# Kernel tuning notes

Hardware: AMD Instinct MI355X
Metric: run time of the kernel (lower is better)

Reference implementation:

```python
import functools
import jax, jax.numpy as jnp
from jax import lax

D_MODEL = 1024
BATCH = 4
SEQ = 4096
DEPTH = 1
DEC_BATCH = 128
DEC_SEQ = 4
PAST_LEN = 2048

HEAD_DIM = 64
WINDOWS = (128, 512, 2048)
DILATIONS = (1, 4, 16)
N_GROUPS = 3
HEADS_PER_GROUP = 4
N_HEADS = N_GROUPS * HEADS_PER_GROUP
ATTN_WIDTH = N_HEADS * HEAD_DIM
ATTN_OUT_WIDTH = HEADS_PER_GROUP * HEAD_DIM
ATTN_SCALE = HEAD_DIM ** -0.5
ROT_DIM = HEAD_DIM // 4
ROPE_THETA = 500000.0
CONV_CH = D_MODEL // 2
CONV_WIDTH = 31
D_FF = 256 * ((8 * D_MODEL // 3 + 255) // 256)
NORM_EPS = 1e-6
IN_SPLITS = (CONV_CH, 2 * CONV_CH, 2 * CONV_CH + ATTN_WIDTH, 2 * CONV_CH + 2 * ATTN_WIDTH, 2 * CONV_CH + 3 * ATTN_WIDTH)
IN_WIDTH = 2 * CONV_CH + 3 * ATTN_WIDTH + 2 * D_MODEL


def rmsnorm(x, g):
    xf = x.astype(jnp.float32)
    y = xf * lax.rsqrt(jnp.mean(xf * xf, axis=-1, keepdims=True) + NORM_EPS)
    return (y * g.astype(jnp.float32)).astype(x.dtype)


def swiglu_ffn(x, w_in, w_out):
    gate, up = jnp.split(x @ w_in, 2, axis=-1)
    return (jax.nn.silu(gate) * up) @ w_out


def rotary(x, pos):
    half = ROT_DIM // 2
    inv = jnp.float32(ROPE_THETA) ** (-jnp.arange(half, dtype=jnp.float32) * (2.0 / ROT_DIM))
    ang = pos.astype(jnp.float32)[:, None] * inv[None, :]
    cos = jnp.cos(ang)[:, None, :]
    sin = jnp.sin(ang)[:, None, :]
    xf = x.astype(jnp.float32)
    x1 = xf[..., :half]
    x2 = xf[..., half:ROT_DIM]
    out = jnp.concatenate([x1 * cos - x2 * sin, x2 * cos + x1 * sin, xf[..., ROT_DIM:]], axis=-1)
    return out.astype(x.dtype)


def mix_project(h, pos, w_in, b_gate, q_norm, k_norm):
    u_a, u_b, q, k, v, gates = jnp.split(h @ w_in, list(IN_SPLITS), axis=-1)
    u = u_a * jax.nn.sigmoid(u_b)
    shp = h.shape[:-1] + (N_HEADS, HEAD_DIM)
    q = rotary(rmsnorm(q.reshape(shp), q_norm), pos)
    k = rotary(rmsnorm(k.reshape(shp), k_norm), pos)
    v = v.reshape(shp)
    gates = jax.nn.sigmoid((gates + b_gate).astype(jnp.float32)).astype(h.dtype)
    return u, q, k, v, gates


def conv_branch(conv_in, conv_w, conv_b, ln_g, ln_b, w_conv_out):
    y = lax.conv_general_dilated(conv_in, conv_w[:, None, :], window_strides=(1,), padding="VALID",
                                 dimension_numbers=("NWC", "WIO", "NWC"), feature_group_count=CONV_CH) + conv_b
    yf = y.astype(jnp.float32)
    mu = jnp.mean(yf, axis=-1, keepdims=True)
    var = jnp.mean(jnp.square(yf - mu), axis=-1, keepdims=True)
    yn = ((yf - mu) * lax.rsqrt(var + NORM_EPS) * ln_g.astype(jnp.float32) + ln_b.astype(jnp.float32)).astype(y.dtype)
    return jax.nn.silu(yn) @ w_conv_out


def _with_prev_block(xb):
    prev = jnp.concatenate([jnp.zeros_like(xb[:, :1]), xb[:, :-1]], axis=1)
    return jnp.concatenate([prev, xb], axis=2)


def _band_scores(q, k, window, dil):
    b, tp, h, e = q.shape
    blk = window // dil
    nb = tp // window
    qb = q.reshape(b, nb, blk, dil, h, e)
    kb = _with_prev_block(k.reshape(b, nb, blk, dil, h, e))
    s = jnp.einsum("bnidhe,bnjdhe->bnidhj", qb, kb).astype(jnp.float32) * ATTN_SCALE
    i = jnp.arange(blk)[:, None]
    j = jnp.arange(2 * blk)[None, :]
    n = jnp.arange(nb)[:, None, None]
    rel = i + blk - j
    valid = (rel >= 0) & (rel <= blk) & (n * blk + j - blk >= 0)
    s = jnp.where(valid[None, :, :, None, None, :], s, -jnp.inf)
    return s.reshape(b, tp, h, 2 * blk)


def _band_values(p, v, window, dil):
    b, tp, h, e = v.shape
    blk = window // dil
    nb = tp // window
    vb = _with_prev_block(v.reshape(b, nb, blk, dil, h, e))
    pb = p.reshape(b, nb, blk, dil, h, 2 * blk).astype(v.dtype)
    return jnp.einsum("bnidhj,bnjdhe->bnidhe", pb, vb).reshape(b, tp, h, e)


def dilated_attention_prompt(q, k, v):
    b, t = q.shape[:2]
    w_max = max(WINDOWS)
    tp = -(-t // w_max) * w_max
    pad = ((0, 0), (0, tp - t), (0, 0), (0, 0))
    q, k, v = jnp.pad(q, pad), jnp.pad(k, pad), jnp.pad(v, pad)
    groups = list(zip(WINDOWS, DILATIONS))
    scores = [_band_scores(q[:, :, g * HEADS_PER_GROUP:(g + 1) * HEADS_PER_GROUP],
                           k[:, :, g * HEADS_PER_GROUP:(g + 1) * HEADS_PER_GROUP], w, d)
              for g, (w, d) in enumerate(groups)]
    p = jax.nn.softmax(jnp.concatenate(scores, axis=-1), axis=-1)
    outs = []
    off = 0
    for g, (w, d) in enumerate(groups):
        nk = scores[g].shape[-1]
        outs.append(_band_values(p[..., off:off + nk], v[:, :, g * HEADS_PER_GROUP:(g + 1) * HEADS_PER_GROUP], w, d))
        off += nk
    out = functools.reduce(jnp.add, outs)
    return out[:, :t].reshape(b, t, ATTN_OUT_WIDTH)


def dilated_attention_sample(q, k_full, v_full):
    b, s_len = q.shape[:2]
    scores, vals = [], []
    for g, (w, d) in enumerate(zip(WINDOWS, DILATIONS)):
        kf, vf = k_full[g], v_full[g]
        past = kf.shape[1] - s_len
        nk = w // d + 1
        idx = past + jnp.arange(s_len)[:, None] - d * jnp.arange(nk)[None, :]
        valid = idx >= 0
        idxc = jnp.maximum(idx, 0)
        kg = jnp.take(kf, idxc, axis=1)
        vals.append(jnp.take(vf, idxc, axis=1))
        sc = jnp.einsum("bshe,bsjhe->bshj", q[:, :, g * HEADS_PER_GROUP:(g + 1) * HEADS_PER_GROUP], kg)
        sc = sc.astype(jnp.float32) * ATTN_SCALE
        scores.append(jnp.where(valid[None, :, None, :], sc, -jnp.inf))
    p = jax.nn.softmax(jnp.concatenate(scores, axis=-1), axis=-1)
    outs = []
    off = 0
    for g in range(N_GROUPS):
        nk = scores[g].shape[-1]
        outs.append(jnp.einsum("bshj,bsjhe->bshe", p[..., off:off + nk].astype(vals[g].dtype), vals[g]))
        off += nk
    out = functools.reduce(jnp.add, outs)
    return out.reshape(b, s_len, ATTN_OUT_WIDTH)


def merge_branches(a, b_attn, gates, w_attn_out, w_out):
    g_a, g_b = jnp.split(gates, 2, axis=-1)
    return (g_a * a + g_b * (b_attn @ w_attn_out)) @ w_out


def setup_inputs(seed: int = 0) -> dict:
    key = jax.random.key(seed)
    ks = iter(jax.random.split(key, 40))
    nrm = lambda shape, scale: scale * jax.random.normal(next(ks), shape, jnp.float32)
    gain = lambda shape: 1.0 + nrm(shape, 0.02)
    L = DEPTH
    lens = [min(w, PAST_LEN) for w in WINDOWS]
    cshape = lambda n: (L, DEC_BATCH, n, HEADS_PER_GROUP, HEAD_DIM)
    return {
        "x_prompt": nrm((BATCH, SEQ, D_MODEL), 1.0),
        "x_sample": nrm((DEC_BATCH, DEC_SEQ, D_MODEL), 1.0),
        "cache_k_w128": nrm(cshape(lens[0]), 1.0),
        "cache_v_w128": nrm(cshape(lens[0]), 1.0),
        "cache_k_w512": nrm(cshape(lens[1]), 1.0),
        "cache_v_w512": nrm(cshape(lens[1]), 1.0),
        "cache_k_w2048": nrm(cshape(lens[2]), 1.0),
        "cache_v_w2048": nrm(cshape(lens[2]), 1.0),
        "state_conv": nrm((L, DEC_BATCH, CONV_WIDTH - 1, CONV_CH), 0.5),
        "ffn1_norm": gain((L, D_MODEL)),
        "ffn1_w_in": nrm((L, D_MODEL, 2 * D_FF), D_MODEL ** -0.5),
        "ffn1_w_out": nrm((L, D_FF, D_MODEL), D_FF ** -0.5),
        "mix_norm": gain((L, D_MODEL)),
        "w_in": nrm((L, D_MODEL, IN_WIDTH), D_MODEL ** -0.5),
        "b_gate": nrm((L, 2 * D_MODEL), 0.02),
        "q_norm": gain((L, N_HEADS, HEAD_DIM)),
        "k_norm": gain((L, N_HEADS, HEAD_DIM)),
        "conv_w": nrm((L, CONV_WIDTH, CONV_CH), CONV_WIDTH ** -0.5),
        "conv_b": nrm((L, CONV_CH), 0.02),
        "conv_ln_g": gain((L, CONV_CH)),
        "conv_ln_b": nrm((L, CONV_CH), 0.02),
        "w_conv_out": nrm((L, CONV_CH, D_MODEL), CONV_CH ** -0.5),
        "w_attn_out": nrm((L, ATTN_OUT_WIDTH, D_MODEL), ATTN_OUT_WIDTH ** -0.5),
        "w_out": nrm((L, D_MODEL, D_MODEL), D_MODEL ** -0.5),
        "ffn2_norm": gain((L, D_MODEL)),
        "ffn2_w_in": nrm((L, D_MODEL, 2 * D_FF), D_MODEL ** -0.5),
        "ffn2_w_out": nrm((L, D_FF, D_MODEL), D_FF ** -0.5),
    }


def reference(x_prompt, x_sample, cache_k_w128, cache_v_w128, cache_k_w512, cache_v_w512, cache_k_w2048, cache_v_w2048,
              state_conv, ffn1_norm, ffn1_w_in, ffn1_w_out, mix_norm, w_in, b_gate, q_norm, k_norm, conv_w, conv_b,
              conv_ln_g, conv_ln_b, w_conv_out, w_attn_out, w_out, ffn2_norm, ffn2_w_in, ffn2_w_out):
    t = x_prompt.shape[1]
    s_len = x_sample.shape[1]
    pos_p = jnp.arange(t)
    pos_s = PAST_LEN + jnp.arange(s_len)
    cache_k = (cache_k_w128, cache_k_w512, cache_k_w2048)
    cache_v = (cache_v_w128, cache_v_w512, cache_v_w2048)
    new_k_p = [[] for _ in range(N_GROUPS)]
    new_v_p = [[] for _ in range(N_GROUPS)]
    new_k_s = [[] for _ in range(N_GROUPS)]
    new_v_s = [[] for _ in range(N_GROUPS)]
    new_conv_p, new_conv_s = [], []
    xp, xs = x_prompt, x_sample
    for l in range(DEPTH):
        xp = xp + 0.5 * swiglu_ffn(rmsnorm(xp, ffn1_norm[l]), ffn1_w_in[l], ffn1_w_out[l])
        xs = xs + 0.5 * swiglu_ffn(rmsnorm(xs, ffn1_norm[l]), ffn1_w_in[l], ffn1_w_out[l])
        hp = rmsnorm(xp, mix_norm[l])
        hs = rmsnorm(xs, mix_norm[l])
        up, qp, kp, vp, gp = mix_project(hp, pos_p, w_in[l], b_gate[l], q_norm[l], k_norm[l])
        us, qs, ks, vs, gs = mix_project(hs, pos_s, w_in[l], b_gate[l], q_norm[l], k_norm[l])
        conv_in_p = jnp.concatenate([jnp.zeros((up.shape[0], CONV_WIDTH - 1, CONV_CH), up.dtype), up], axis=1)
        conv_in_s = jnp.concatenate([state_conv[l].astype(us.dtype), us], axis=1)
        a_p = conv_branch(conv_in_p, conv_w[l], conv_b[l], conv_ln_g[l], conv_ln_b[l], w_conv_out[l])
        a_s = conv_branch(conv_in_s, conv_w[l], conv_b[l], conv_ln_g[l], conv_ln_b[l], w_conv_out[l])
        new_conv_p.append(conv_in_p[:, -(CONV_WIDTH - 1):])
        new_conv_s.append(conv_in_s[:, -(CONV_WIDTH - 1):])
        b_p = dilated_attention_prompt(qp, kp, vp)
        k_full, v_full = [], []
        for g, w in enumerate(WINDOWS):
            hsl = slice(g * HEADS_PER_GROUP, (g + 1) * HEADS_PER_GROUP)
            kf = jnp.concatenate([cache_k[g][l].astype(ks.dtype), ks[:, :, hsl]], axis=1)
            vf = jnp.concatenate([cache_v[g][l].astype(vs.dtype), vs[:, :, hsl]], axis=1)
            k_full.append(kf)
            v_full.append(vf)
            keep_p = min(w, t)
            keep_s = min(w, PAST_LEN + s_len)
            new_k_p[g].append(kp[:, t - keep_p:, hsl])
            new_v_p[g].append(vp[:, t - keep_p:, hsl])
            new_k_s[g].append(kf[:, kf.shape[1] - keep_s:])
            new_v_s[g].append(vf[:, vf.shape[1] - keep_s:])
        b_s = dilated_attention_sample(qs, k_full, v_full)
        xp = xp + merge_branches(a_p, b_p, gp, w_attn_out[l], w_out[l])
        xs = xs + merge_branches(a_s, b_s, gs, w_attn_out[l], w_out[l])
        xp = xp + 0.5 * swiglu_ffn(rmsnorm(xp, ffn2_norm[l]), ffn2_w_in[l], ffn2_w_out[l])
        xs = xs + 0.5 * swiglu_ffn(rmsnorm(xs, ffn2_norm[l]), ffn2_w_in[l], ffn2_w_out[l])
    return (xp, xs,
            jnp.stack(new_k_p[0]), jnp.stack(new_v_p[0]), jnp.stack(new_k_p[1]), jnp.stack(new_v_p[1]),
# ... rest of the reference not shown
```

## Files before the change

kernel.hip:

```cpp
#include <hip/hip_runtime.h>
#include <cstdio>
#include <cstdint>
namespace pg8 {
#define PG8_LAS __attribute__((address_space(3)))
typedef unsigned short bf16_t;
typedef short bf16x8 __attribute__((ext_vector_type(8)));
typedef float f32x4 __attribute__((ext_vector_type(4)));
typedef unsigned u32x4 __attribute__((ext_vector_type(4)));
constexpr int BM = 256, BK = 64, HALF = 128, HTB = HALF * BK * 2  , STAGE_BYTES = 8 * HTB, NXCD = 8, WGM = 8;

__host__ __device__ __forceinline__ int lds_byte(int r, int c) { const int st = (r >> 4) * 2 + (c >> 5), rr = r & 15, cc = c & 31, ob = rr * 64 + cc * 2; return st * 1024 + (ob ^ (((ob >> 9) & 1) << 5)); }
__host__ __device__ __forceinline__ void stage_rc(int b, int& R, int& C) { const int st = b / 1024, sb = b % 1024, swz = sb ^ (((sb >> 9) & 1) << 5); R = (st >> 1) * 16 + swz / 64; C = (st & 1) * 32 + (swz % 64) / 2; }
__host__ __device__ __forceinline__ int perm32(int rho) { const int n = rho >> 4, i = rho & 15; return 8 * (i >> 2) + 4 * n + (i & 3); }

struct Unit { int pm, pn; };
struct Gemm { const bf16_t* A; const bf16_t* Bt; int M, N, K; };

struct StaticOrder {
    int nM, nN, nwg, G, c;
    __host__ __device__ void init(int M, int N, int G_, int c_) { nM = M / BM; nN = N / BM; nwg = nM * nN; G = G_; c = c_; }
    __host__ __device__ bool next(int i, Unit& u) const {
        const long L = (long)i * G + c; if (L >= nwg) return false;
        int wgid = (int)L; { const int q = nwg / NXCD, r = nwg % NXCD, xcd = wgid % NXCD, off = wgid / NXCD; wgid = (xcd < r ? xcd * (q + 1) : r * (q + 1) + (xcd - r) * q) + off; }
        const int nig = WGM * nN, gid = wgid / nig, fm = gid * WGM, gsz = (nM - fm) < WGM ? (nM - fm) : WGM;
// ... 280 lines not shown
        PG8_STAGE(PG8_SB(0, 0), cB, voffB); PG8_STAGE(PG8_SB(0, 1), cB + hstep, voffB); PG8_STAGE(PG8_SA(0, 0), cA, voffA); PG8_STAGE(PG8_SA(0, 1), cA + hstep, voffA);
        if (wr == 1) PG8_BAR;
        PG8_WAIT_V(2); PG8_BAR;
        PG8_STAGE(PG8_SB(1, 0), cB + kstep, voffB); PG8_STAGE(PG8_SA(1, 0), cA + kstep, voffA); PG8_STAGE(PG8_SB(1, 1), cB + hstep + kstep, voffB);
        PG8_WAIT_V(6); PG8_BAR;
    } else {
        PG8_STAGE(PG8_SB(0, 0), cB, voffB); PG8_STAGE(PG8_SA(0, 0), cA, voffA); PG8_STAGE(PG8_SB(0, 1), cB + hstep, voffB); PG8_STAGE(PG8_SA(0, 1), cA + hstep, voffA);
        if (wr == 1) PG8_BAR;
        PG8_WAIT_V(4); PG8_BAR;
        PG8_STAGE(PG8_SB(1, 0), cB + kstep, voffB); PG8_STAGE(PG8_SA(1, 0), cA + kstep, voffA); PG8_STAGE(PG8_SB(1, 1), cB + hstep + kstep, voffB);
        PG8_WAIT_V(6); PG8_BAR;
    }
    for (;;) {
        const bool has_next = S.next(ui + 1, nxt);
        const char* nA = has_next ? (const char*)g.A + (size_t)nxt.pm * tstep : cA; const char* nB = has_next ? (const char*)g.Bt + (size_t)nxt.pn * tstep : cB;
        for (int t = 0; t < nt; t += 2) {
            const bool last = (t == nt - 2);
            const char* a1 = cA + (size_t)(t + 1) * kstep;
            const char* a2 = last ? nA : cA + (size_t)(t + 2) * kstep; const char* b2 = last ? nB : cB + (size_t)(t + 2) * kstep;
            const char* a3 = a2 + kstep; const char* b3 = b2 + kstep;
            if (last && has_next) S.a_ready(nxt);
            if constexpr (SP2) {
            PG8_LDB(B0, 0, 0); PG8_LDB(B1, 0, 1); PG8_SCHED; PG8_LDA(At, 0, 0); PG8_STAGE(PG8_SA(1, 1), a1 + hstep, voffA);
            PG8_WAIT_V(8); PG8_WAIT_L(0); PG8_BAR; PG8_MMA(0, 0, At, B0); PG8_MMA(0, 1, At, B1); PG8_BAR; PG8_SCHED;
            PG8_LDA(At, 0, 1); PG8_STAGE(PG8_SB(0, 0), b2, voffB); PG8_STAGE(PG8_SB(0, 1), b2 + hstep, voffB); PG8_STAGE(PG8_SA(0, 0), a2, voffA);
            PG8_WAIT_V(8); PG8_WAIT_L(0); PG8_BAR; PG8_MMA(1, 0, At, B0); PG8_MMA(1, 1, At, B1); PG8_BAR; PG8_SCHED;
            PG8_LDB(B0, 1, 0); PG8_LDB(B1, 1, 1); PG8_SCHED; PG8_LDA(At, 1, 0); PG8_STAGE(PG8_SA(0, 1), a2 + hstep, voffA);
            PG8_WAIT_V(8); PG8_WAIT_L(0); PG8_BAR; PG8_MMA(0, 0, At, B0); PG8_MMA(0, 1, At, B1); PG8_BAR; PG8_SCHED;
            PG8_LDA(At, 1, 1); PG8_STAGE(PG8_SB(1, 0), b3, voffB); PG8_STAGE(PG8_SB(1, 1), b3 + hstep, voffB); PG8_STAGE(PG8_SA(1, 0), a3, voffA);
            PG8_WAIT_V(8); PG8_WAIT_L(0); PG8_BAR; PG8_MMA(1, 0, At, B0); PG8_MMA(1, 1, At, B1); PG8_BAR; PG8_SCHED;
            } else {
            PG8_LDB(B0, 0, 0); PG8_SCHED; PG8_LDA(At, 0, 0); PG8_STAGE(PG8_SA(1, 1), a1 + hstep, voffA);
            PG8_WAIT_L(8); PG8_BAR; PG8_WAIT_L(0); PG8_MMA(0, 0, At, B0); PG8_BAR; PG8_SCHED;
            PG8_LDB(B1, 0, 1); PG8_STAGE(PG8_SB(0, 0), b2, voffB);
            PG8_BAR; PG8_WAIT_L(0); PG8_MMA(0, 1, At, B1); PG8_BAR;
            PG8_LDA(At, 0, 1); PG8_STAGE(PG8_SA(0, 0), a2, voffA);
            PG8_BAR; PG8_WAIT_L(0); PG8_MMA(1, 0, At, B0); PG8_BAR; PG8_SCHED;
            PG8_STAGE(PG8_SB(0, 1), b2 + hstep, voffB);
            PG8_WAIT_V(6); PG8_BAR; PG8_MMA(1, 1, At, B1); PG8_BAR;
            PG8_LDB(B0, 1, 0); PG8_SCHED; PG8_LDA(At, 1, 0); PG8_STAGE(PG8_SA(0, 1), a2 + hstep, voffA);
            PG8_WAIT_L(8); PG8_BAR; PG8_WAIT_L(0); PG8_MMA(0, 0, At, B0); PG8_BAR; PG8_SCHED;
            PG8_LDB(B1, 1, 1); PG8_STAGE(PG8_SB(1, 0), b3, voffB);
            PG8_BAR; PG8_WAIT_L(0); PG8_MMA(0, 1, At, B1); PG8_BAR;
            PG8_LDA(At, 1, 1); PG8_STAGE(PG8_SA(1, 0), a3, voffA);
            PG8_BAR; PG8_WAIT_L(0); PG8_MMA(1, 0, At, B0); PG8_BAR; PG8_SCHED;
            PG8_STAGE(PG8_SB(1, 1), b3 + hstep, voffB);
            PG8_WAIT_V(6); PG8_BAR; PG8_MMA(1, 1, At, B1); PG8_BAR;
            }
        }
        if constexpr (ALIGN_EPI) { if (wr == 0) PG8_BAR; }
        if constexpr (!Epi::AFTER_DRAIN) { E(acc, cur, wr, wc, fr, fq); S.done(cur); }
        if (!has_next) break;
#pragma unroll
        for (int a = 0; a < 2; ++a)
#pragma unroll
            for (int b = 0; b < 2; ++b)
#pragma unroll
                for (int m = 0; m < 4; ++m)
#pragma unroll
                    for (int n = 0; n < 2; ++n) acc[a][b][m][n] = (f32x4){0.f, 0.f, 0.f, 0.f};
        cur = nxt; cA = nA; cB = nB; ++ui;
        if constexpr (ALIGN_EPI) { if (wr == 1) PG8_BAR; }
    }
    PG8_WAIT_V(0);
    if constexpr (!ALIGN_EPI) { if (wr == 0) PG8_BAR; }
    PG8_BAR;
    if constexpr (Epi::AFTER_DRAIN) { E.fused(acc, cur, wr, wc, fr, fq, lds, wid, lane); S.done(cur); }
#undef PG8_SA
#undef PG8_SB
#undef PG8_STAGE
#undef PG8_LDA
#undef PG8_LDB
#undef PG8_MMA
#undef PG8_WAIT_V
#undef PG8_WAIT_L
#undef PG8_BAR
#undef PG8_SCHED
}
}

#ifndef MK_N_LAUNCHES
#define MK_N_LAUNCHES 1
#endif
constexpr int N_PHASES = 12;
constexpr int TP = 16384, TS = 512, T = TP + TS, D = 1024, FF = 2816, NIN = 5376;
#define GAS __attribute__((address_space(1)))
#define LAS __attribute__((address_space(3)))
typedef unsigned short bf16;
typedef float f32x4 __attribute__((ext_vector_type(4)));
typedef float f32x16 __attribute__((ext_vector_type(16)));
typedef short bf16x8 __attribute__((ext_vector_type(8)));
typedef unsigned v4u __attribute__((ext_vector_type(4)));
typedef unsigned v2u __attribute__((ext_vector_type(2)));

constexpr size_t al256(size_t x) { return (x + 255) & ~(size_t)255; }
constexpr size_t WS_BAR = 0, WS_CTL = 16384, WS_BAR_BYTES = 32768;
constexpr size_t WS_RSS0 = WS_BAR_BYTES, WS_RSS1 = WS_RSS0 + al256((size_t)T * 4), WS_RSS2 = WS_RSS1 + al256((size_t)T * 4);
constexpr size_t WS_ROT = WS_RSS2 + al256((size_t)T * 4);
constexpr size_t WS_QKN = WS_ROT + al256((size_t)4100 * 16 * 4);
constexpr size_t WS_W1 = WS_QKN + al256((size_t)1536 * 4);
constexpr size_t WS_W2 = WS_W1 + (size_t)2 * FF * D * 2;
constexpr size_t WS_W3 = WS_W2 + (size_t)D * FF * 2;
constexpr size_t WS_W4A = WS_W3 + (size_t)NIN * D * 2;
constexpr size_t WS_W4B = WS_W4A + (size_t)D * 512 * 2;
constexpr size_t WS_W5 = WS_W4B + (size_t)D * 256 * 2;
constexpr size_t WS_W6 = WS_W5 + (size_t)D * D * 2;
constexpr size_t WS_W7 = WS_W6 + (size_t)2 * FF * D * 2;
constexpr size_t WS_XB = WS_W7 + (size_t)D * FF * 2;
constexpr size_t WS_ACT = WS_XB + (size_t)T * D * 2;
constexpr size_t WS_X1 = WS_ACT + (size_t)T * FF * 2;
constexpr size_t WS_X1B = WS_X1 + (size_t)T * D * 4;
constexpr size_t WS_U = WS_X1B + (size_t)T * D * 2;
constexpr size_t WS_Q = WS_U + (size_t)T * 512 * 2;
constexpr size_t WS_K = WS_Q + (size_t)T * 768 * 2;
constexpr size_t WS_V = WS_K + (size_t)T * 768 * 2;
constexpr size_t WS_G = WS_V + (size_t)T * 768 * 2;
constexpr size_t WS_CONVF = WS_G + (size_t)T * 2048 * 2;
constexpr size_t WS_OG = WS_CONVF + (size_t)T * 512 * 2;
constexpr size_t WS_ML = WS_OG + (size_t)3 * T * 256 * 2;
constexpr size_t WS_BATT = WS_ML + (size_t)3 * T * 8 * 4;
constexpr size_t WS_TMP = WS_BATT + (size_t)T * 256 * 2;
constexpr size_t WS_MIX = WS_TMP + (size_t)T * D * 4;
constexpr size_t WS_X2 = WS_MIX + (size_t)T * D * 2;
constexpr size_t WS_X2B = WS_X2 + (size_t)T * D * 4;
constexpr size_t WS_END = WS_X2B + (size_t)T * D * 2;

constexpr size_t O_CP = 22806528, O_KS0 = 22867968, O_CS = 199028736;

constexpr int LDS_BYTES = 131072 + 1024;

__device__ __forceinline__ unsigned f2bf(float f) { unsigned u = __builtin_bit_cast(unsigned, f); return (u + 0x7fffu + ((u >> 16) & 1u)) >> 16; }
__device__ __forceinline__ unsigned pk2(float lo, float hi) { return f2bf(lo) | (f2bf(hi) << 16); }
__device__ __forceinline__ float bf2f_g(unsigned short h) { return __builtin_bit_cast(float, (unsigned)h << 16); }
__device__ __forceinline__ float bfl(unsigned w) { return __builtin_bit_cast(float, w << 16); }
__device__ __forceinline__ float bfh(unsigned w) { return __builtin_bit_cast(float, w & 0xffff0000u); }
__device__ __forceinline__ float wave_sum(float v) {
#pragma unroll
    for (int o = 1; o < 64; o <<= 1) v += __shfl_xor(v, o);
    return v;
}

struct Args { const float* in[27]; float* out; unsigned char* ws; int ph_lo, ph_hi; };

__device__ __forceinline__ int perm32(int rho) { const int n = rho >> 4, i = rho & 15; return 8 * (i >> 2) + 4 * n + (i & 3); }
template <int MAP> __device__ __forceinline__ int src_col(int nd) {
    if (MAP == 0) return (nd & ~31) + perm32(nd & 31);
    const int pn = nd >> 8, w = nd & 255, bj = w >> 7, rem = w & 127, wc = rem >> 5, slot = rem & 31;
    if (MAP == 1) return bj * FF + pn * 128 + wc * 32 + perm32(slot);
    if (pn < 4) return bj * 512 + pn * 128 + wc * 32 + perm32(slot);
    if (pn < 13) {
        int dim;
        if (pn < 10 && bj == 0) { const int fq = (slot & 15) >> 2, n = slot >> 4, e = slot & 3; dim = fq < 2 ? 4 * fq + 8 * n + e : 8 * fq + 4 * n + e; }
        else dim = 32 * bj + perm32(slot);
        return 1024 + (pn - 4) * 256 + wc * 64 + dim;
    }
    return 3328 + (pn - 13) * 256 + bj * 128 + wc * 32 + perm32(slot);
}
template <int MAP> __device__ __forceinline__ void p0_transpose_item(const float* W, int K, int Ns, int Nd, bf16* WT, const float* gain, LAS float* scr, int item, int lane) {
    const int nblk = Nd / 32, kb = item / nblk, nb = item % nblk, k0 = 64 * kb, n0 = 32 * nb;
    const int sc = src_col<MAP>(n0 + (lane & 31));
    float tv[32];
#pragma unroll
    for (int i = 0; i < 32; ++i) { const int kk = 2 * i + (lane >> 5); tv[i] = __builtin_nontemporal_load(W + (size_t)(k0 + kk) * Ns + sc); }
    if (gain) {
#pragma unroll
        for (int i = 0; i < 32; ++i) tv[i] *= gain[k0 + 2 * i + (lane >> 5)]; }
#pragma unroll
    for (int i = 0; i < 32; ++i) scr[(2 * i + (lane >> 5)) * 33 + (lane & 31)] = tv[i];
    asm volatile("s_waitcnt lgkmcnt(0)" ::: "memory");
    const int c = lane & 7;
#pragma unroll
    for (int j = 0; j < 4; ++j) { const int n = (lane >> 3) + 8 * j; const LAS float* s = scr + (8 * c) * 33 + n;
        v4u o; o.x = pk2(s[0 * 33], s[1 * 33]); o.y = pk2(s[2 * 33], s[3 * 33]); o.z = pk2(s[4 * 33], s[5 * 33]); o.w = pk2(s[6 * 33], s[7 * 33]);
        *(v4u*)(WT + (size_t)(n0 + n) * K + k0 + 8 * c) = o; }
    asm volatile("s_waitcnt lgkmcnt(0)" ::: "memory");
}
constexpr int N_CHUNKS = 5376 + 128;
__device__ __forceinline__ void copy_chunk(const Args& a, int id, int tid) {
    const float* src; float* dst; int nrows;
    if (id < 5376) {
        int g, r;
        if (id < 256) { g = 0; r = id; } else if (id < 1280) { g = 1; r = id - 256; } else { g = 2; r = id - 1280; }
        const int W = 128 << (2 * g), cpb = 1 << (2 * g);
        const int kv = r / (128 * cpb), r2 = r % (128 * cpb), b = r2 / cpb, ch = r2 % cpb, row0 = ch * 128;
        nrows = (W - 4 - row0) < 128 ? (W - 4 - row0) : 128;
        size_t oks = O_KS0; for (int gg = 0; gg < g; ++gg) oks += (size_t)2 * 128 * (128 << (2 * gg)) * 256;
        oks += (size_t)kv * 128 * W * 256;
        src = a.in[2 + 2 * g + kv] + ((size_t)b * W + 4 + row0) * 256; dst = a.out + oks + ((size_t)b * W + row0) * 256;
    } else { const int b = id - 5376; src = a.in[8] + ((size_t)b * 30 + 4) * 512; dst = a.out + O_CS + (size_t)b * 30 * 512; nrows = 52; }
    const int n4 = nrows * 64; const f32x4* s4 = (const f32x4*)src; f32x4* d4 = (f32x4*)dst;
    f32x4 v[16];
#pragma unroll
    for (int k = 0; k < 16; ++k) { const int i = tid + 512 * k; if (i < n4) v[k] = __builtin_nontemporal_load(s4 + i); }
#pragma unroll
    for (int k = 0; k < 16; ++k) { const int i = tid + 512 * k; if (i < n4) __builtin_nontemporal_store(v[k], d4 + i); }
}
__device__ __forceinline__ void filler(const Args& a, unsigned* ctl, int phase, unsigned my_units, unsigned total_units, volatile LAS unsigned* misc, int tid) {
    unsigned* done = ctl + 64 * (1 + phase);
    if (tid == 0) { if (total_units) __hip_atomic_fetch_add(done, my_units, __ATOMIC_RELAXED, __HIP_MEMORY_SCOPE_AGENT);
        unsigned id = N_CHUNKS;
        if (!total_units || __hip_atomic_load(done, __ATOMIC_RELAXED, __HIP_MEMORY_SCOPE_AGENT) < total_units) id = __hip_atomic_fetch_add(ctl, 1u, __ATOMIC_RELAXED, __HIP_MEMORY_SCOPE_AGENT);
        misc[16] = id; }
    __syncthreads();
    unsigned id = misc[16];
    for (int it = 1; id < (unsigned)N_CHUNKS; ++it) {
        unsigned nxt = N_CHUNKS;
        if (tid == 0) { if (!total_units || __hip_atomic_load(done, __ATOMIC_RELAXED, __HIP_MEMORY_SCOPE_AGENT) < total_units) nxt = __hip_atomic_fetch_add(ctl, 1u, __ATOMIC_RELAXED, __HIP_MEMORY_SCOPE_AGENT); }
        copy_chunk(a, (int)id, tid);
        if (tid == 0) misc[16 + (it & 1)] = nxt;
        __syncthreads();
        id = misc[16 + (it & 1)];
    }
}
__device__ __forceinline__ unsigned grab(unsigned* ctr, volatile LAS unsigned* misc, int& it, int tid) {
    if (tid == 0) misc[20 + (it & 1)] = __hip_atomic_fetch_add(ctr, 1u, __ATOMIC_RELAXED, __HIP_MEMORY_SCOPE_AGENT);
    __syncthreads();
    const unsigned v = (unsigned)__builtin_amdgcn_readfirstlane((int)misc[20 + (it & 1)]); ++it; return v;
}
__device__ __forceinline__ unsigned units_of(int nwg, int G, int c) { return (c >= 0 && c < G && c < nwg) ? (unsigned)((nwg - c + G - 1) / G) : 0u; }

__device__ __forceinline__ void p0_prologue(const Args& a, LAS unsigned char* lds, int G, int bid, int tid) {
    const int wave = tid >> 6, lane = tid & 63;
    LAS float* scr = (LAS float*)(lds + wave * 16384);
    const int gw = bid * 8 + wave, NGW = G * 8;
    unsigned char* ws = a.ws;
    constexpr int I_IN = (D / 64) * (2 * FF / 32), I_OUT = (FF / 64) * (D / 32), I_3 = (D / 64) * (NIN / 32), I_4A = (512 / 64) * (D / 32), I_4B = (256 / 64) * (D / 32), I_5 = (D / 64) * (D / 32);
    constexpr int NITEMS = 2 * I_IN + 2 * I_OUT + I_3 + I_4A + I_4B + I_5;
    for (int it = gw; it < NITEMS; it += NGW) {
        int r = it;
        if (r < I_IN) { p0_transpose_item<1>(a.in[10], D, 2 * FF, 2 * FF, (bf16*)(ws + WS_W1), a.in[9], scr, r, lane); continue; } r -= I_IN;
        if (r < I_IN) { p0_transpose_item<1>(a.in[25], D, 2 * FF, 2 * FF, (bf16*)(ws + WS_W6), a.in[24], scr, r, lane); continue; } r -= I_IN;
        if (r < I_OUT) { p0_transpose_item<0>(a.in[11], FF, D, D, (bf16*)(ws + WS_W2), nullptr, scr, r, lane); continue; } r -= I_OUT;
        if (r < I_OUT) { p0_transpose_item<0>(a.in[26], FF, D, D, (bf16*)(ws + WS_W7), nullptr, scr, r, lane); continue; } r -= I_OUT;
        if (r < I_3) { p0_transpose_item<2>(a.in[13], D, NIN, NIN, (bf16*)(ws + WS_W3), a.in[12], scr, r, lane); continue; } r -= I_3;
        if (r < I_4A) { p0_transpose_item<0>(a.in[21], 512, D, D, (bf16*)(ws + WS_W4A), nullptr, scr, r, lane); continue; } r -= I_4A;
        if (r < I_4B) { p0_transpose_item<0>(a.in[22], 256, D, D, (bf16*)(ws + WS_W4B), nullptr, scr, r, lane); continue; } r -= I_4B;
        p0_transpose_item<0>(a.in[23], D, D, D, (bf16*)(ws + WS_W5), nullptr, scr, r, lane);
    }
    float* rss0 = (float*)(ws + WS_RSS0); float* rss1 = (float*)(ws + WS_RSS1); float* rss2 = (float*)(ws + WS_RSS2);
    bf16* XB = (bf16*)(ws + WS_XB);
    for (int m0 = gw; m0 < T; m0 += 2 * NGW) {
        f32x4 v[2][4]; float ssq[2];
#pragma unroll
        for (int u = 0; u < 2; ++u) { const int m = m0 + u * NGW; if (m < T) { const float* xr = (m < TP) ? a.in[0] + (size_t)m * D : a.in[1] + (size_t)(m - TP) * D; const f32x4* x4 = (const f32x4*)xr + lane;
#pragma unroll
            for (int j = 0; j < 4; ++j) v[u][j] = __builtin_nontemporal_load(x4 + 64 * j); } }
#pragma unroll
        for (int u = 0; u < 2; ++u) { const int m = m0 + u * NGW; if (m < T) { float sq = 0.f;
#pragma unroll
            for (int j = 0; j < 4; ++j) sq += (v[u][j][0] * v[u][j][0] + v[u][j][1] * v[u][j][1]) + (v[u][j][2] * v[u][j][2] + v[u][j][3] * v[u][j][3]);
            ssq[u] = wave_sum(sq);
            if (lane == 0) { rss0[m] = ssq[u]; rss1[m] = 0.f; rss2[m] = 0.f; }
            v2u* o8 = (v2u*)(XB + (size_t)m * D) + lane;
#pragma unroll
            for (int j = 0; j < 4; ++j) { v2u w; w.x = pk2(v[u][j][0], v[u][j][1]); w.y = pk2(v[u][j][2], v[u][j][3]); o8[64 * j] = w; } } }
    }
    const size_t gtid = (size_t)bid * 512 + tid, nthr = (size_t)G * 512;
    float* rot = (float*)(ws + WS_ROT);
    for (size_t i = gtid; i < (size_t)4100 * 8; i += nthr) {
        const int p = (int)(i >> 3), f = (int)(i & 7); const int pos = p < 4096 ? p : 2048 + (p - 4096);
        const double inv = exp2(-(double)f * (18.931568569324174 / 8.0));
        const double rev = (double)pos * inv * 0.15915494309189535;
        const double fr = rev - rint(rev);
        const float ang = (float)(fr * 6.283185307179586);
        rot[(size_t)p * 16 + f] = __builtin_amdgcn_cosf((float)fr); rot[(size_t)p * 16 + 8 + f] = __builtin_amdgcn_sinf((float)fr); (void)ang;
    }
    { float* qkn = (float*)(ws + WS_QKN); for (size_t i = gtid; i < 1536; i += nthr) qkn[i] = i < 768 ? a.in[15][i] : a.in[16][i - 768]; }
}

__device__ __forceinline__ int crow(int r, int hi) { return (r & 3) + 8 * (r >> 2) + 4 * hi; }
constexpr int KS_STRIDE = 144, VT_OFF = 384 * KS_STRIDE, VT_STRIDE = 776;
struct AttnU { int b, g, h, d, r, i0, hc; };
__device__ __forceinline__ AttnU attn_decode(int unit) {
    AttnU u; u.b = unit / 192; int rem = unit % 192; u.g = rem / 64; rem %= 64; u.h = rem / 16; const int x = rem % 16;
    const int dsh = 2 * u.g, nblk = 16 >> dsh; u.d = 1 << dsh; u.r = x / nblk; u.i0 = (x % nblk) * 256; u.hc = (4 * u.g + u.h) * 64; return u;
}
__device__ __forceinline__ void attn_load(const AttnU& u, const bf16* Kb, const bf16* Vb, int tid, v4u (&kv)[6], v4u (&vv)[6]) {
#pragma unroll
    for (int k = 0; k < 6; ++k) { const int q = tid + 512 * k, s = q >> 3, c = q & 7, i = u.i0 - 128 + s;
        if (i >= 0) { const size_t off = ((size_t)u.b * 4096 + (size_t)i * u.d + u.r) * 768 + u.hc + 8 * c; kv[k] = *(const v4u*)(Kb + off); vv[k] = *(const v4u*)(Vb + off); }
        else { kv[k] = (v4u){0u, 0u, 0u, 0u}; vv[k] = (v4u){0u, 0u, 0u, 0u}; } }
}
__device__ __forceinline__ void attn_write(LAS unsigned char* lds, int tid, const v4u (&kv)[6], const v4u (&vv)[6]) {
#pragma unroll
    for (int k = 0; k < 6; ++k) { const int q = tid + 512 * k, s = q >> 3, c = q & 7;
        *(LAS v4u*)(lds + s * KS_STRIDE + 16 * c) = kv[k];
#pragma unroll
        for (int e = 0; e < 4; ++e) { const unsigned w = vv[k][e];
            *(LAS unsigned short*)(lds + VT_OFF + (8 * c + 2 * e) * VT_STRIDE + s * 2) = (unsigned short)(w & 0xffffu);
            *(LAS unsigned short*)(lds + VT_OFF + (8 * c + 2 * e + 1) * VT_STRIDE + s * 2) = (unsigned short)(w >> 16); } }
}
__device__ __forceinline__ void attn_qload(const AttnU& u, const bf16* Q, int tid, bf16x8 (&qf)[4]) {
    const int w = tid >> 6, lane = tid & 63, ql = lane & 31, hi = lane >> 5;
    const size_t qrow = (size_t)u.b * 4096 + (size_t)(u.i0 + 32 * w + ql) * u.d + u.r;
// ... 172 lines not shown
#define XB_SPIN(cond, bar) do { unsigned _sp = 0; while (cond) { __builtin_amdgcn_s_sleep(1); \
    if ((++_sp & 255u) == 0u) { if (xb_ld(&(bar)[XB_TMO])) break; if (_sp > XB_SPIN_CAP) { atomicAdd(&(bar)[XB_TMO], 1u); break; } } } } while (0)

struct XcdBarrier {
    unsigned* bar; unsigned x;
    volatile LAS unsigned* st;
};

__device__ __forceinline__ XcdBarrier xcd_barrier_post(unsigned* bar, volatile LAS unsigned* st) {
    XcdBarrier b; b.bar = bar; b.x = xb_xcc_id(); b.st = st;
    if (threadIdx.x == 0) (void)xb_add(&bar[XB_XCNT(b.x)], 1u);
    return b;
}
__device__ __forceinline__ void xcd_barrier_complete(unsigned* bar, unsigned x, unsigned& nloc, unsigned& nx) {
    const unsigned G = gridDim.x * gridDim.y * gridDim.z;
    unsigned sum, cnt, mine, sp = 0u;
    for (;;) {
        sum = 0u; cnt = 0u; mine = 0u;
#pragma unroll
        for (unsigned j = 0; j < 16; ++j) { const unsigned c = xb_ld(&bar[XB_XCNT(j)]); sum += c; cnt += (c > 0u) ? 1u : 0u; mine = (j == x) ? c : mine; }
        if (sum == G) break;
        __builtin_amdgcn_s_sleep(1);
        if ((++sp & 255u) == 0u) { if (xb_ld(&bar[XB_TMO])) break; if (sp > XB_SPIN_CAP) { atomicAdd(&bar[XB_TMO], 1u); break; } }
    }
    nloc = mine > 0u ? mine : 1u; nx = cnt > 0u ? cnt : 1u;
}

__device__ __forceinline__ void xcd_barrier(const XcdBarrier& b) {
    asm volatile("s_waitcnt vmcnt(0)" ::: "memory");
    __syncthreads();
    if (threadIdx.x == 0) {
        unsigned* bar = b.bar;
        __builtin_amdgcn_s_waitcnt(0);
        unsigned nloc = b.st[0], nx = b.st[1];
        if (nloc == 0u) { xcd_barrier_complete(bar, b.x, nloc, nx); b.st[0] = nloc; b.st[1] = nx; }
        const unsigned old = xb_add(&bar[XB_XSUB(b.x)], 1u);
        const unsigned gen = old / nloc;
        if (old + 1u == (gen + 1u) * nloc) {
            __builtin_amdgcn_fence(__ATOMIC_RELEASE, "agent");
            asm volatile("s_waitcnt vmcnt(0)" ::: "memory");
            const unsigned og = xb_add(&bar[XB_TOP], 1u);
            const unsigned tg = og / nx;
            if (og + 1u == (tg + 1u) * nx) xb_add(&bar[XB_TOPGEN], 1u);
            else XB_SPIN(xb_ld(&bar[XB_TOPGEN]) == tg, bar);
            __builtin_amdgcn_fence(__ATOMIC_ACQUIRE, "agent");
            xb_add(&bar[XB_XGEN(b.x)], 1u);
            asm volatile("s_waitcnt vmcnt(0)" ::: "memory");
        } else {
            XB_SPIN(xb_ld(&bar[XB_XGEN(b.x)]) == gen, bar);
            __builtin_amdgcn_fence(__ATOMIC_ACQUIRE, "agent");
            asm volatile("s_waitcnt vmcnt(0)" ::: "memory");
        }
    }
    __syncthreads();
}
__global__ void __launch_bounds__(512, 2) mk_fwd(Args args) {
    extern __shared__ __attribute__((aligned(16))) unsigned char lds_raw[];
    LAS unsigned char* lds = (LAS unsigned char*)lds_raw;
    const int tid = threadIdx.x, G = gridDim.x, bid = blockIdx.x;
    unsigned char* ws = args.ws;
    const int lo = args.ph_lo, hi = args.ph_hi;
#define IN(k) (lo <= (k) && (k) < hi)
#define SEAM(k) do { if (IN(k) && IN((k) + 1)) { xcd_barrier(bar); } } while (0)
    volatile LAS unsigned* MISC = (volatile LAS unsigned*)(lds + 131072);
    if (tid < 64) MISC[tid] = 0u;
    __syncthreads();
    unsigned* fctl = (unsigned*)(ws + WS_CTL);
    XcdBarrier bar; bar.bar = (unsigned*)(ws + WS_BAR); bar.x = 0; bar.st = nullptr;
    if (hi - lo > 1) bar = xcd_barrier_post((unsigned*)(ws + WS_BAR), MISC + 8);
    float* rss0 = (float*)(ws + WS_RSS0); float* rss1 = (float*)(ws + WS_RSS1); float* rss2 = (float*)(ws + WS_RSS2);
    bf16* XB = (bf16*)(ws + WS_XB); bf16* ACT = (bf16*)(ws + WS_ACT); float* X1 = (float*)(ws + WS_X1); bf16* X1B = (bf16*)(ws + WS_X1B);
    bf16* Ub = (bf16*)(ws + WS_U); bf16* Qb = (bf16*)(ws + WS_Q); bf16* Kb = (bf16*)(ws + WS_K); bf16* Vb = (bf16*)(ws + WS_V); bf16* Gb = (bf16*)(ws + WS_G);
    bf16* CONVF = (bf16*)(ws + WS_CONVF); bf16* OG = (bf16*)(ws + WS_OG); float* ML = (float*)(ws + WS_ML); bf16* BATT = (bf16*)(ws + WS_BATT);
    float* TMP = (float*)(ws + WS_TMP); bf16* MIX = (bf16*)(ws + WS_MIX); float* X2 = (float*)(ws + WS_X2); bf16* X2B = (bf16*)(ws + WS_X2B);

    if (IN(0)) { p0_prologue(args, lds, G, bid, tid); }
    SEAM(0);
    const bf16* W1 = (const bf16*)(ws + WS_W1); const bf16* W2 = (const bf16*)(ws + WS_W2); const bf16* W3 = (const bf16*)(ws + WS_W3); const bf16* W4A = (const bf16*)(ws + WS_W4A);
    const bf16* W4B = (const bf16*)(ws + WS_W4B); const bf16* W5 = (const bf16*)(ws + WS_W5); const bf16* W6 = (const bf16*)(ws + WS_W6); const bf16* W7 = (const bf16*)(ws + WS_W7);
#define GEMM(EPI, Aop, Bop, Nn, Kk, nM_, pmoff, Gs, cs, Eobj) do { pg8::Gemm g_{Aop, Bop, T, Nn, Kk}; pg8::SubOrder S_; S_.init(nM_, (Nn) / 256, pmoff, Gs, cs); \
        pg8::gemm_phase<EPI, pg8::SubOrder, true, true>(lds, g_, S_, Eobj); } while (0)
    if (IN(1)) {
        pg8::EpiSwiGLU E{rss0, ACT};
        GEMM(pg8::EpiSwiGLU, XB, W1, 2 * FF, D, 64, 0, G, bid, E);
        GEMM(pg8::EpiSwiGLU, XB, W1, 2 * FF, D, 2, 64, 44, bid - 128, E);
        filler(args, fctl, 1, units_of(64 * 22, G, bid) + units_of(44, 44, bid - 128), 64 * 22 + 44, MISC, tid);
    }
    SEAM(1);
    if (IN(2)) {
        pg8::EpiResid<true> E{args.in[0], args.in[1] - (size_t)TP * D, X1, X1B, rss1, 0.5f};
        GEMM(pg8::EpiResid<true>, ACT, W2, D, FF, 64, 0, G, bid, E);
    }
    SEAM(2);
    if (IN(3)) {
        { pg8::EpiIn E{rss1, Ub, Qb, Gb, args.in[14], (const float*)(ws + WS_QKN), (const float*)(ws + WS_ROT), args.out};
          GEMM(pg8::EpiIn, X1B, W3, NIN, D, 64, 0, G - 8, bid < G - 8 ? bid : -1, E); }
        { pg8::EpiResid<true> E{args.in[0], args.in[1] - (size_t)TP * D, X1, X1B, rss1, 0.5f};
          GEMM(pg8::EpiResid<true>, ACT, W2, D, FF, 2, 64, 8, bid - (G - 8), E); }
        filler(args, fctl, 3, units_of(64 * 21, G - 8, bid < G - 8 ? bid : 1 << 30) + units_of(8, 8, bid - (G - 8)), 64 * 21 + 8, MISC, tid);
    }
    SEAM(3);
    if (IN(4)) {
        { pg8::EpiIn E{rss1, Ub, Qb, Gb, args.in[14], (const float*)(ws + WS_QKN), (const float*)(ws + WS_ROT), args.out};
          GEMM(pg8::EpiIn, X1B, W3, NIN, D, 2, 64, 42, bid, E); }
        int it = 0; unsigned id = grab(fctl + 64 * 20, MISC, it, tid);
        {
            v4u kv[6], vv[6]; AttnU cur = attn_decode(id < 768u ? (int)id : 0);
            if (id < 768u) attn_load(cur, Kb, Vb, tid, kv, vv);
            while (id < 768u) {
                __syncthreads();
                attn_write(lds, tid, kv, vv);
                __syncthreads();
                bf16x8 qf[4]; attn_qload(cur, Qb, tid, qf);
                const unsigned nid = grab(fctl + 64 * 20, MISC, it, tid);
                const AttnU nxt = attn_decode(nid < 768u ? (int)nid : 0);
                if (nid < 768u) attn_load(nxt, Kb, Vb, tid, kv, vv);
                attn_compute(lds, cur, qf, OG, ML, tid);
                cur = nxt; id = nid;
            }
        }
        {   float cw[31];
#pragma unroll
            for (int j = 0; j < 31; ++j) cw[j] = *(const float*)((const char*)args.in[17] + j * 2048 + (unsigned)tid * 4u);
            while (id < 768u + 512u) { conv_unit<32, false>(args, lds, Ub, CONVF, cw, (int)id - 768, tid); id = grab(fctl + 64 * 20, MISC, it, tid); }
        }
    }
    SEAM(4);
    if (IN(5)) {
        combine_groups(OG, ML, BATT, 0, TP, (size_t)bid * 512 + tid, (size_t)G * 512);
        __syncthreads();
        { pg8::EpiGateA E{Gb, TMP}; GEMM(pg8::EpiGateA, CONVF, W4A, D, 512, 64, 0, G, bid, E); }
        int it = 0; int tq = tid; asm volatile("" : "+v"(tq));
        for (;;) { const unsigned id = grab(fctl + 64 * 21, MISC, it, tq); if (id >= 512u) break;
            if (id < 384u) attn_sample_g12(args, lds, Qb, Kb, Vb, OG, ML, (int)(id / 3u), (int)(id % 3u), tq);
            else { float cw[31];
#pragma unroll
                for (int j = 0; j < 31; ++j) cw[j] = *(const float*)((const char*)args.in[17] + j * 2048 + (unsigned)tq * 4u);
                conv_unit<4, true>(args, lds, Ub, CONVF, cw, (int)id - 384, tq); } }
    }
    SEAM(5);
    if (IN(6)) {
        { pg8::EpiGateB E{Gb, TMP, MIX}; GEMM(pg8::EpiGateB, BATT, W4B, D, 256, 64, 0, G, bid, E); }
        combine_groups(OG, ML, BATT, TP, T, (size_t)bid * 512 + tid, (size_t)G * 512);
        __syncthreads();
        { pg8::EpiGateA E{Gb, TMP}; GEMM(pg8::EpiGateA, CONVF, W4A, D, 512, 2, 64, 8, bid, E); }
        filler(args, fctl, 6, 1u + units_of(8, 8, bid), 256 + 8, MISC, tid);
    }
    SEAM(6);
    if (IN(7)) {
        { pg8::EpiResid<true> E{X1, X1, X2, X2B, rss2, 1.0f}; GEMM(pg8::EpiResid<true>, MIX, W5, D, D, 64, 0, G, bid, E); }
        { pg8::EpiGateB E{Gb, TMP, MIX}; GEMM(pg8::EpiGateB, BATT, W4B, D, 256, 2, 64, 8, bid, E); }
        filler(args, fctl, 7, 1u + units_of(8, 8, bid), 256 + 8, MISC, tid);
    }
    SEAM(7);
    if (IN(8)) {
        { pg8::EpiSwiGLU E{rss2, ACT}; GEMM(pg8::EpiSwiGLU, X2B, W6, 2 * FF, D, 64, 0, G - 8, bid < G - 8 ? bid : -1, E); }
        { pg8::EpiResid<true> E{X1, X1, X2, X2B, rss2, 1.0f}; GEMM(pg8::EpiResid<true>, MIX, W5, D, D, 2, 64, 8, bid - (G - 8), E); }
        filler(args, fctl, 8, units_of(64 * 22, G - 8, bid < G - 8 ? bid : 1 << 30) + units_of(8, 8, bid - (G - 8)), 64 * 22 + 8, MISC, tid);
    }
    SEAM(8);
    if (IN(9)) {
        pg8::EpiResid<false> E{X2, X2, args.out, nullptr, nullptr, 0.5f};
        GEMM(pg8::EpiResid<false>, ACT, W7, D, FF, 64, 0, G, bid, E);
    }
    SEAM(9);
    if (IN(10)) {
        { pg8::EpiSwiGLU E{rss2, ACT}; GEMM(pg8::EpiSwiGLU, X2B, W6, 2 * FF, D, 2, 64, 44, bid, E); }
        filler(args, fctl, 10, units_of(44, 44, bid), 44, MISC, tid);
    }
    SEAM(10);
    if (IN(11)) {
        { pg8::EpiResid<false> E{X2, X2, args.out, nullptr, nullptr, 0.5f}; GEMM(pg8::EpiResid<false>, ACT, W7, D, FF, 2, 64, 8, bid, E); }
        filler(args, fctl, 11, 0u, 0u, MISC, tid);
    }
#undef IN
#undef SEAM
}

extern "C" void kernel_launch(void* const* d_in, const int* in_sizes, int n_in, void* d_out, int out_size, void* d_ws, size_t ws_size, hipStream_t stream) {
    static int grid = 0;
    if (grid == 0) {
        int dev = 0, cus = 0, per_cu = 0;
        if (n_in != 27 || ws_size < WS_END) { fprintf(stderr, "kernel_launch: unexpected n_in %d / ws %zu (need %zu)\n", n_in, ws_size, (size_t)WS_END); grid = -1; return; }
        (void)hipGetDevice(&dev);
        (void)hipDeviceGetAttribute(&cus, hipDeviceAttributeMultiprocessorCount, dev);
        if (hipFuncSetAttribute((const void*)mk_fwd, hipFuncAttributeMaxDynamicSharedMemorySize, LDS_BYTES) != hipSuccess) { fprintf(stderr, "kernel_launch: hipFuncSetAttribute failed\n"); grid = -1; return; }
        if (hipOccupancyMaxActiveBlocksPerMultiprocessor(&per_cu, (const void*)mk_fwd, 512, LDS_BYTES) != hipSuccess || per_cu < 1) { fprintf(stderr, "kernel_launch: occupancy query failed (%d)\n", per_cu); per_cu = 1; }
        (void)hipGetLastError();
        grid = cus;
        fprintf(stderr, "kernel_launch: cus %d per_cu %d grid %d\n", cus, per_cu, grid);
    }
    if (grid < 0) return;
    Args a{};
    for (int i = 0; i < 27; ++i) a.in[i] = (const float*)d_in[i];
    a.out = (float*)d_out; a.ws = (unsigned char*)d_ws;
    if (hipMemsetAsync((char*)d_ws + WS_BAR, 0, WS_BAR_BYTES, stream) != hipSuccess) { fprintf(stderr, "kernel_launch: memset failed\n"); return; }
#if MK_N_LAUNCHES == 1
    a.ph_lo = 0; a.ph_hi = N_PHASES;
    hipLaunchKernelGGL(mk_fwd, dim3(grid), dim3(512), LDS_BYTES, stream, a);
#else
    for (int p = 0; p < N_PHASES; ++p) { a.ph_lo = p; a.ph_hi = p + 1; hipLaunchKernelGGL(mk_fwd, dim3(grid), dim3(512), LDS_BYTES, stream, a); }
#endif
}
```

Before: 1.401 ms.

## Fold sample-group FFN2 up-projection into phase 8 and rebalance workgroup splits

```diff
diff --git a/kernel.hip b/kernel.hip
--- a/kernel.hip
+++ b/kernel.hip
@@ -386,7 +386,7 @@
 #ifndef MK_N_LAUNCHES
 #define MK_N_LAUNCHES 1
 #endif
-constexpr int N_PHASES = 12;
+constexpr int N_PHASES = 11;
 constexpr int TP = 16384, TS = 512, T = TP + TS, D = 1024, FF = 2816, NIN = 5376;
 #define GAS __attribute__((address_space(1)))
 #define LAS __attribute__((address_space(3)))
@@ -480,7 +480,8 @@
     asm volatile("s_waitcnt lgkmcnt(0)" ::: "memory");
 }
 constexpr int N_CHUNKS = 5376 + 128;
-__device__ __forceinline__ void copy_chunk(const Args& a, int id, int tid) {
+struct ChunkD { const f32x4* s4; f32x4* d4; int n4; };
+__device__ __forceinline__ ChunkD chunk_desc(const Args& a, int id) {
     const float* src; float* dst; int nrows;
     if (id < 5376) {
         int g, r;
@@ -492,12 +493,15 @@
         oks += (size_t)kv * 128 * W * 256;
         src = a.in[2 + 2 * g + kv] + ((size_t)b * W + 4 + row0) * 256; dst = a.out + oks + ((size_t)b * W + row0) * 256;
     } else { const int b = id - 5376; src = a.in[8] + ((size_t)b * 30 + 4) * 512; dst = a.out + O_CS + (size_t)b * 30 * 512; nrows = 52; }
-    const int n4 = nrows * 64; const f32x4* s4 = (const f32x4*)src; f32x4* d4 = (f32x4*)dst;
-    f32x4 v[16];
-#pragma unroll
-    for (int k = 0; k < 16; ++k) { const int i = tid + 512 * k; if (i < n4) v[k] = __builtin_nontemporal_load(s4 + i); }
-#pragma unroll
-    for (int k = 0; k < 16; ++k) { const int i = tid + 512 * k; if (i < n4) __builtin_nontemporal_store(v[k], d4 + i); }
+    ChunkD d; d.s4 = (const f32x4*)src; d.d4 = (f32x4*)dst; d.n4 = nrows * 64; return d;
+}
+__device__ __forceinline__ void copy_chunk(const Args& a, int id, int tid) {
+    const ChunkD c0 = chunk_desc(a, id);
+    f32x4 v0[16];
+#pragma unroll
+    for (int k = 0; k < 16; ++k) { const int i = tid + 512 * k; if (i < c0.n4) v0[k] = __builtin_nontemporal_load(c0.s4 + i); }
+#pragma unroll
+    for (int k = 0; k < 16; ++k) { const int i = tid + 512 * k; if (i < c0.n4) __builtin_nontemporal_store(v0[k], c0.d4 + i); }
 }
 __device__ __forceinline__ void filler(const Args& a, unsigned* ctl, int phase, unsigned my_units, unsigned total_units, volatile LAS unsigned* misc, int tid) {
     unsigned* done = ctl + 64 * (1 + phase);
@@ -506,14 +510,14 @@
         if (!total_units || __hip_atomic_load(done, __ATOMIC_RELAXED, __HIP_MEMORY_SCOPE_AGENT) < total_units) id = __hip_atomic_fetch_add(ctl, 1u, __ATOMIC_RELAXED, __HIP_MEMORY_SCOPE_AGENT);
         misc[16] = id; }
     __syncthreads();
-    unsigned id = misc[16];
+    unsigned id = (unsigned)__builtin_amdgcn_readfirstlane((int)misc[16]);
     for (int it = 1; id < (unsigned)N_CHUNKS; ++it) {
         unsigned nxt = N_CHUNKS;
         if (tid == 0) { if (!total_units || __hip_atomic_load(done, __ATOMIC_RELAXED, __HIP_MEMORY_SCOPE_AGENT) < total_units) nxt = __hip_atomic_fetch_add(ctl, 1u, __ATOMIC_RELAXED, __HIP_MEMORY_SCOPE_AGENT); }
         copy_chunk(a, (int)id, tid);
         if (tid == 0) misc[16 + (it & 1)] = nxt;
         __syncthreads();
-        id = misc[16 + (it & 1)];
+        id = (unsigned)__builtin_amdgcn_readfirstlane((int)misc[16 + (it & 1)]);
     }
 }
 __device__ __forceinline__ unsigned grab(unsigned* ctr, volatile LAS unsigned* misc, int& it, int tid) {
@@ -852,9 +856,9 @@
         pg8::gemm_phase<EPI, pg8::SubOrder, true, true>(lds, g_, S_, Eobj); } while (0)
     if (IN(1)) {
         pg8::EpiSwiGLU E{rss0, ACT};
-        GEMM(pg8::EpiSwiGLU, XB, W1, 2 * FF, D, 64, 0, G, bid, E);
-        GEMM(pg8::EpiSwiGLU, XB, W1, 2 * FF, D, 2, 64, 44, bid - 128, E);
-        filler(args, fctl, 1, units_of(64 * 22, G, bid) + units_of(44, 44, bid - 128), 64 * 22 + 44, MISC, tid);
+        GEMM(pg8::EpiSwiGLU, XB, W1, 2 * FF, D, 64, 0, G - 12, bid < G - 12 ? bid : -1, E);
+        GEMM(pg8::EpiSwiGLU, XB, W1, 2 * FF, D, 2, 64, 44, bid - 192, E);
+        filler(args, fctl, 1, units_of(64 * 22, G - 12, bid < G - 12 ? bid : -1) + units_of(44, 44, bid - 192), 64 * 22 + 44, MISC, tid);
     }
     SEAM(1);
     if (IN(2)) {
@@ -864,10 +868,10 @@
     SEAM(2);
     if (IN(3)) {
         { pg8::EpiIn E{rss1, Ub, Qb, Gb, args.in[14], (const float*)(ws + WS_QKN), (const float*)(ws + WS_ROT), args.out};
-          GEMM(pg8::EpiIn, X1B, W3, NIN, D, 64, 0, G - 8, bid < G - 8 ? bid : -1, E); }
+          GEMM(pg8::EpiIn, X1B, W3, NIN, D, 64, 0, G - 24, bid < G - 24 ? bid : -1, E); }
         { pg8::EpiResid<true> E{args.in[0], args.in[1] - (size_t)TP * D, X1, X1B, rss1, 0.5f};
           GEMM(pg8::EpiResid<true>, ACT, W2, D, FF, 2, 64, 8, bid - (G - 8), E); }
-        filler(args, fctl, 3, units_of(64 * 21, G - 8, bid < G - 8 ? bid : 1 << 30) + units_of(8, 8, bid - (G - 8)), 64 * 21 + 8, MISC, tid);
+        filler(args, fctl, 3, units_of(64 * 21, G - 24, bid < G - 24 ? bid : -1) + units_of(8, 8, bid - (G - 8)), 64 * 21 + 8, MISC, tid);
     }
     SEAM(3);
     if (IN(4)) {
@@ -924,9 +928,16 @@
     }
     SEAM(7);
     if (IN(8)) {
-        { pg8::EpiSwiGLU E{rss2, ACT}; GEMM(pg8::EpiSwiGLU, X2B, W6, 2 * FF, D, 64, 0, G - 8, bid < G - 8 ? bid : -1, E); }
+        { pg8::EpiSwiGLU E{rss2, ACT}; GEMM(pg8::EpiSwiGLU, X2B, W6, 2 * FF, D, 64, 0, G - 20, bid < G - 20 ? bid : -1, E); }
         { pg8::EpiResid<true> E{X1, X1, X2, X2B, rss2, 1.0f}; GEMM(pg8::EpiResid<true>, MIX, W5, D, D, 2, 64, 8, bid - (G - 8), E); }
-        filler(args, fctl, 8, units_of(64 * 22, G - 8, bid < G - 8 ? bid : 1 << 30) + units_of(8, 8, bid - (G - 8)), 64 * 22 + 8, MISC, tid);
+        if (bid >= G - 20) {
+            unsigned* cnt = fctl + 64 * 24;
+            if (bid >= G - 8) { __threadfence(); __syncthreads(); if (tid == 0) __hip_atomic_fetch_add(cnt, 1u, __ATOMIC_RELEASE, __HIP_MEMORY_SCOPE_AGENT); }
+            if (tid == 0) { unsigned sp = 0; while (__hip_atomic_load(cnt, __ATOMIC_ACQUIRE, __HIP_MEMORY_SCOPE_AGENT) < 8u) { __builtin_amdgcn_s_sleep(8); if (++sp > (1u << 22)) break; } }
+            __syncthreads(); __threadfence();
+            pg8::EpiSwiGLU E{rss2, ACT}; GEMM(pg8::EpiSwiGLU, X2B, W6, 2 * FF, D, 2, 64, 20, bid - (G - 20), E);
+        }
+        filler(args, fctl, 8, units_of(64 * 22, G - 20, bid < G - 20 ? bid : -1) + units_of(8, 8, bid - (G - 8)) + units_of(44, 20, bid - (G - 20)), 64 * 22 + 8 + 44, MISC, tid);
     }
     SEAM(8);
     if (IN(9)) {
@@ -935,13 +946,8 @@
     }
     SEAM(9);
     if (IN(10)) {
-        { pg8::EpiSwiGLU E{rss2, ACT}; GEMM(pg8::EpiSwiGLU, X2B, W6, 2 * FF, D, 2, 64, 44, bid, E); }
-        filler(args, fctl, 10, units_of(44, 44, bid), 44, MISC, tid);
-    }
-    SEAM(10);
-    if (IN(11)) {
         { pg8::EpiResid<false> E{X2, X2, args.out, nullptr, nullptr, 0.5f}; GEMM(pg8::EpiResid<false>, ACT, W7, D, FF, 2, 64, 8, bid, E); }
-        filler(args, fctl, 11, 0u, 0u, MISC, tid);
+        filler(args, fctl, 10, 0u, 0u, MISC, tid);
     }
 #undef IN
 #undef SEAM
```

Measured after the change: 1.380 ms. No clear change (-1.5%).
